# Performance work log

Measured on AMD Instinct MI355X. Metric: run time of the kernel, lower is better.

Reference implementation:

```python
"""Hybrid chunk-causal streaming-encoder trunk: DEPTH layers of
[adaLN-modulated RMSNorm -> three parallel token mixers (forgetting attention,
multi-head latent attention, stick-breaking attention) -> per-branch projection
to D_MODEL -> per-channel sigmoid-gated merge -> output projection -> gated residual]
followed by [adaLN-modulated RMSNorm -> SwiGLU FFN -> gated residual], then a final RMSNorm.

Inputs:  x (BATCH, SEQ, D_MODEL) float32, c (BATCH, D_MODEL) float32,
         positions (BATCH, SEQ) int32 absolute frame indices, plus per-layer weights.
Output:  (BATCH, SEQ, D_MODEL).
"""
import jax, jax.numpy as jnp
from jax import lax
import numpy as np

D_MODEL = 1024
BATCH = 8
SEQ = 4096
DEPTH = 2

CHUNK = 64
Q_BLOCK = 128
EPS = 1e-6
HEAD_DIM = 64
FOX_HEADS = 8
FOX_W = FOX_HEADS * HEAD_DIM
SB_HEADS = 8
SB_W = SB_HEADS * HEAD_DIM
MLA_HEADS = 8
MLA_Q_RANK = 384
MLA_KV_RANK = 256
MLA_NOPE = 64
MLA_ROPE = 32
MLA_V = 64
MLA_W = MLA_HEADS * MLA_V
ROPE_BASE = 10000.0
N_BRANCH = 3
D_FF = -(-8 * D_MODEL // (3 * 256)) * 256

SPLIT_WIDTHS = (3 * FOX_W, FOX_HEADS, MLA_Q_RANK, MLA_KV_RANK, MLA_ROPE, 3 * SB_W, N_BRANCH * D_MODEL)
IN_WIDTH = int(sum(SPLIT_WIDTHS))
SPLIT_POINTS = [int(p) for p in np.cumsum(SPLIT_WIDTHS)[:-1]]


def rms_norm(x, g):
    xf = x.astype(jnp.float32)
    y = xf * lax.rsqrt(jnp.mean(xf * xf, axis=-1, keepdims=True) + EPS)
    return (y * g.astype(jnp.float32)).astype(x.dtype)


def rope_tables(positions, dim):
    half = dim // 2
    inv = ROPE_BASE ** (-jnp.arange(half, dtype=jnp.float32) / half)
    ang = positions.astype(jnp.float32)[..., None] * inv
    return jnp.cos(ang), jnp.sin(ang)


def apply_rope(x, cos, sin):
    x1, x2 = jnp.split(x.astype(jnp.float32), 2, axis=-1)
    out = jnp.concatenate([x1 * cos - x2 * sin, x1 * sin + x2 * cos], axis=-1)
    return out.astype(x.dtype)


def to_heads(t, n_heads):
    b, s, w = t.shape
    return t.reshape(b, s, n_heads, w // n_heads).transpose(0, 2, 1, 3)


def merge_heads(t):
    b, h, s, d = t.shape
    return t.transpose(0, 2, 1, 3).reshape(b, s, h * d)


def to_blocks(t):
    b, h, s = t.shape[:3]
    t = t.reshape((b, h, s // Q_BLOCK, Q_BLOCK) + t.shape[3:])
    return jnp.moveaxis(t, 2, 0)


def from_blocks(t):
    nb, b, h, qb = t.shape[:4]
    return jnp.moveaxis(t, 0, 2).reshape((b, h, nb * qb) + t.shape[4:])


def fox_attention(q, k, v, log_f):
    s = q.shape[2]
    scale = q.shape[-1] ** -0.5
    cum = jnp.cumsum(log_f, axis=-1)
    kpos = jnp.arange(s)
    starts = jnp.arange(s // Q_BLOCK) * Q_BLOCK

    def block(args):
        qb, fq, start = args
        qpos = start + jnp.arange(Q_BLOCK)
        logits = jnp.einsum('bhqd,bhkd->bhqk', qb, k, preferred_element_type=jnp.float32) * scale
        logits = logits + fq[..., None] - cum[..., None, :]
        logits = jnp.where(kpos[None, :] <= qpos[:, None], logits, -jnp.inf)
        p = jax.nn.softmax(logits, axis=-1)
        return jnp.einsum('bhqk,bhkd->bhqd', p.astype(v.dtype), v)

    return from_blocks(lax.map(block, (to_blocks(q), to_blocks(cum), starts)))


def mla_attention(q_nope, q_rope, k_nope, k_rope, v):
    s = q_nope.shape[2]
    scale = (MLA_NOPE + MLA_ROPE) ** -0.5
    kchunk = jnp.arange(s) // CHUNK
    starts = jnp.arange(s // Q_BLOCK) * Q_BLOCK

    def block(args):
        qn, qr, start = args
        qchunk = (start + jnp.arange(Q_BLOCK)) // CHUNK
        logits = (jnp.einsum('bhqn,bhkn->bhqk', qn, k_nope, preferred_element_type=jnp.float32)
                  + jnp.einsum('bhqr,bkr->bhqk', qr, k_rope, preferred_element_type=jnp.float32)) * scale
        logits = jnp.where(kchunk[None, :] <= qchunk[:, None], logits, -jnp.inf)
        p = jax.nn.softmax(logits, axis=-1)
        return jnp.einsum('bhqk,bhkv->bhqv', p.astype(v.dtype), v)

    return from_blocks(lax.map(block, (to_blocks(q_nope), to_blocks(q_rope), starts)))


def stick_breaking_attention(q, k, v):
    s = q.shape[2]
    scale = q.shape[-1] ** -0.5
    kpos = jnp.arange(s)
    starts = jnp.arange(s // Q_BLOCK) * Q_BLOCK

    def block(args):
        qb, start = args
        qpos = start + jnp.arange(Q_BLOCK)
        mask = kpos[None, :] < qpos[:, None]
        z = jnp.einsum('bhqd,bhkd->bhqk', qb, k, preferred_element_type=jnp.float32) * scale
        log_beta = jax.nn.log_sigmoid(z)
        log_keep = jnp.where(mask, jax.nn.log_sigmoid(-z), 0.0)
        suffix = lax.cumsum(log_keep, axis=3, reverse=True) - log_keep
        a = jnp.where(mask, jnp.exp(log_beta + suffix), 0.0)
        return jnp.einsum('bhqk,bhkd->bhqd', a.astype(v.dtype), v)

    return from_blocks(lax.map(block, (to_blocks(q), starts)))


def setup_inputs(seed: int = 0) -> dict:
    key = jax.random.key(seed)
    ks = jax.random.split(key, 24)

    def nrm(k, shape, fan_in, gain=1.0):
        return jax.random.normal(k, shape, jnp.float32) * (gain * fan_in ** -0.5)

    def gain(k, shape):
        return 1.0 + 0.1 * jax.random.normal(k, shape, jnp.float32)

    x = jax.random.normal(ks[0], (BATCH, SEQ, D_MODEL), jnp.float32)
    c = jax.random.normal(ks[1], (BATCH, D_MODEL), jnp.float32)
    offs = jax.random.randint(ks[2], (BATCH, 1), 0, 10000, dtype=jnp.int32)
    positions = jnp.arange(SEQ, dtype=jnp.int32)[None, :] + offs
    return {
        "x": x,
        "c": c,
        "positions": positions,
        "g_mix": gain(ks[3], (DEPTH, D_MODEL)),
        "w_ada": nrm(ks[4], (DEPTH, D_MODEL, 6 * D_MODEL), D_MODEL, 0.5),
        "b_ada": 0.01 * jax.random.normal(ks[5], (DEPTH, 6 * D_MODEL), jnp.float32),
        "w_in": nrm(ks[6], (DEPTH, D_MODEL, IN_WIDTH), D_MODEL),
        "b_fox_f": jax.random.uniform(ks[7], (DEPTH, FOX_HEADS), jnp.float32, 1.0, 5.0),
        "g_mla_q": gain(ks[8], (DEPTH, MLA_Q_RANK)),
        "w_mla_uq": nrm(ks[9], (DEPTH, MLA_Q_RANK, MLA_HEADS * (MLA_NOPE + MLA_ROPE)), MLA_Q_RANK),
        "g_mla_kv": gain(ks[10], (DEPTH, MLA_KV_RANK)),
        "w_mla_ukv": nrm(ks[11], (DEPTH, MLA_KV_RANK, MLA_HEADS * (MLA_NOPE + MLA_V)), MLA_KV_RANK),
        "w_o_fox": nrm(ks[12], (DEPTH, FOX_W, D_MODEL), FOX_W),
        "w_o_mla": nrm(ks[13], (DEPTH, MLA_W, D_MODEL), MLA_W),
        "w_o_sb": nrm(ks[14], (DEPTH, SB_W, D_MODEL), SB_W),
        "w_out": nrm(ks[15], (DEPTH, D_MODEL, D_MODEL), D_MODEL),
        "g_ffn": gain(ks[16], (DEPTH, D_MODEL)),
        "w_ffn_gate": nrm(ks[17], (DEPTH, D_MODEL, D_FF), D_MODEL),
        "w_ffn_up": nrm(ks[18], (DEPTH, D_MODEL, D_FF), D_MODEL),
        "w_ffn_down": nrm(ks[19], (DEPTH, D_FF, D_MODEL), D_FF),
        "g_final": gain(ks[20], (D_MODEL,)),
    }


def reference(x, c, positions, g_mix, w_ada, b_ada, w_in, b_fox_f, g_mla_q, w_mla_uq, g_mla_kv,
              w_mla_ukv, w_o_fox, w_o_mla, w_o_sb, w_out, g_ffn, w_ffn_gate, w_ffn_up, w_ffn_down,
              g_final):
    b, s, d = x.shape
    cos, sin = rope_tables(positions, MLA_ROPE)
    cond = jax.nn.silu(c)
    for l in range(DEPTH):
        mod = (cond @ w_ada[l] + b_ada[l]).reshape(b, 6, d)
        sh_a, sc_a, gt_a, sh_f, sc_f, gt_f = [mod[:, i, None, :] for i in range(6)]

        u = rms_norm(x, g_mix[l]) * (1 + sc_a) + sh_a
        proj = u @ w_in[l]
        fox_qkv, fox_f, mla_ql, mla_kvl, mla_kr, sb_qkv, gate_logit = jnp.split(proj, SPLIT_POINTS, axis=-1)

        fq, fk, fv = [to_heads(t, FOX_HEADS) for t in jnp.split(fox_qkv, 3, axis=-1)]
        log_f = jax.nn.log_sigmoid((fox_f + b_fox_f[l]).astype(jnp.float32)).transpose(0, 2, 1)
        y_fox = merge_heads(fox_attention(fq, fk, fv, log_f))

        cq = rms_norm(mla_ql, g_mla_q[l])
        q = to_heads(cq @ w_mla_uq[l], MLA_HEADS)
        q_nope = q[..., :MLA_NOPE]
        q_rope = apply_rope(q[..., MLA_NOPE:], cos[:, None], sin[:, None])
        ckv = rms_norm(mla_kvl, g_mla_kv[l])
        kv = to_heads(ckv @ w_mla_ukv[l], MLA_HEADS)
        k_nope, mla_v = kv[..., :MLA_NOPE], kv[..., MLA_NOPE:]
        k_rope = apply_rope(mla_kr, cos, sin)
        y_mla = merge_heads(mla_attention(q_nope, q_rope, k_nope, k_rope, mla_v))

        sq, sk, sv = [to_heads(t, SB_HEADS) for t in jnp.split(sb_qkv, 3, axis=-1)]
        y_sb = merge_heads(stick_breaking_attention(sq, sk, sv))

        g = jax.nn.sigmoid(gate_logit.astype(jnp.float32)).astype(x.dtype).reshape(b, s, N_BRANCH, d)
        merged = (g[:, :, 0] * (y_fox @ w_o_fox[l])
                  + g[:, :, 1] * (y_mla @ w_o_mla[l])
                  + g[:, :, 2] * (y_sb @ w_o_sb[l]))
        x = x + gt_a * (merged @ w_out[l])

        u = rms_norm(x, g_ffn[l]) * (1 + sc_f) + sh_f
        h = jax.nn.silu(u @ w_ffn_gate[l]) * (u @ w_ffn_up[l])
        x = x + gt_f * (h @ w_ffn_down[l])
    return rms_norm(x, g_final)
```

## Files before the change

### kernel.hip

```cpp
#include <hip/hip_runtime.h>
#include <hip/hip_cooperative_groups.h>
#include <cstdint>
#include <cstdio>
namespace cg = cooperative_groups;

#ifndef MEGA
#define MEGA 1
#endif

typedef unsigned short bf16_t;
typedef short bf16x8 __attribute__((ext_vector_type(8)));
typedef float f32x16 __attribute__((ext_vector_type(16)));
typedef float f32x4 __attribute__((ext_vector_type(4)));
typedef unsigned u32x2 __attribute__((ext_vector_type(2)));
#define DI __device__ __forceinline__
typedef unsigned u32x4 __attribute__((ext_vector_type(4)));
#define GLOAD16(dst, ptr) asm volatile("global_load_dwordx4 %0, %1, off" : "=v"(dst) : "v"(ptr))
#define GLOAD4(dst, ptr)  asm volatile("global_load_dword %0, %1, off" : "=v"(dst) : "v"(ptr))
#define MFMA(a, b, c) __builtin_amdgcn_mfma_f32_32x32x16_bf16((a), (b), (c), 0, 0, 0)

namespace pg8 {
#define PG8_LAS __attribute__((address_space(3)))
typedef unsigned short bf16_t;
typedef short bf16x8 __attribute__((ext_vector_type(8)));
typedef float f32x4 __attribute__((ext_vector_type(4)));
typedef unsigned u32x4 __attribute__((ext_vector_type(4)));
constexpr int BM = 256, BK = 64, HALF = 128, HTB = HALF * BK * 2  , STAGE_BYTES = 8 * HTB, NXCD = 8, WGM = 8;

__host__ __device__ __forceinline__ int lds_byte(int r, int c) { const int st = (r >> 4) * 2 + (c >> 5), rr = r & 15, cc = c & 31, ob = rr * 64 + cc * 2; return st * 1024 + (ob ^ (((ob >> 9) & 1) << 5)); }
__host__ __device__ __forceinline__ void stage_rc(int b, int& R, int& C) { const int st = b / 1024, sb = b % 1024, swz = sb ^ (((sb >> 9) & 1) << 5); R = (st >> 1) * 16 + swz / 64; C = (st & 1) * 32 + (swz % 64) / 2; }
__host__ __device__ __forceinline__ int perm32(int rho) { const int n = rho >> 4, i = rho & 15; return 8 * (i >> 2) + 4 * n + (i & 3); }

struct Unit { int pm, pn; };
struct Gemm { const bf16_t* A; const bf16_t* Bt; int M, N, K; };

struct StaticOrder {
    int nM, nN, nwg, G, c;
    __host__ __device__ void init(int M, int N, int G_, int c_) { nM = M / BM; nN = N / BM; nwg = nM * nN; G = G_; c = c_; }
    __host__ __device__ bool next(int i, Unit& u) const {
        const long L = (long)i * G + c; if (L >= nwg) return false;
        int wgid = (int)L; { const int q = nwg / NXCD, r = nwg % NXCD, xcd = wgid % NXCD, off = wgid / NXCD; wgid = (xcd < r ? xcd * (q + 1) : r * (q + 1) + (xcd - r) * q) + off; }
        const int nig = WGM * nN, gid = wgid / nig, fm = gid * WGM, gsz = (nM - fm) < WGM ? (nM - fm) : WGM;
        u.pm = fm + ((wgid % nig) % gsz); u.pn = (wgid % nig) / gsz; return true;
    }
    __device__ __forceinline__ void a_ready(const Unit&) const {}
    __device__ __forceinline__ void done(const Unit&) const {}
};
template <class Epi, class Sched, bool ALIGN_EPI = false, bool SP2 = false>
__device__ __forceinline__ void gemm_phase(PG8_LAS unsigned char* lds, const Gemm g, const Sched& S, const Epi& E) {
    int tid = threadIdx.x; asm volatile("" : "+v"(tid)); const int wid = __builtin_amdgcn_readfirstlane(tid >> 6), lane = tid & 63, wr = wid >> 2, wc = wid & 3, fr = lane & 15, fq = lane >> 4;
    const int K = g.K, nt = K / BK;
    unsigned voffA[2], voffB[2];
#pragma unroll
    for (int i = 0; i < 2; ++i) { int R, C; stage_rc(tid * 16 + i * 8192, R, C); const int Rb = Epi::PERM ? ((R & ~31) + perm32(R & 31)) : R;
        voffA[i] = (unsigned)(R * K + C) * 2u; voffB[i] = (unsigned)(Rb * K + C) * 2u; }
    const size_t kstep = (size_t)(BK * 2);
    const size_t hstep = (size_t)HALF * K * 2;
    const size_t tstep = 2 * hstep;
    const unsigned ldsw = (unsigned)wid * 1024u;
    const int aoff = lds_byte(wr * 64 + fr, fq * 8), boff = lds_byte(wc * 32 + fr, fq * 8);
#define PG8_SA(b, h) (((b) * 2 + (h)) * HTB)
#define PG8_SB(b, h) ((4 + (b) * 2 + (h)) * HTB)
#define PG8_STAGE(bufoff, gbase, voff) do { _Pragma("unroll") for (int _i = 0; _i < 2; ++_i) \
        __builtin_amdgcn_global_load_lds((const unsigned*)((const char*)(gbase) + (voff)[_i]), (PG8_LAS unsigned*)(lds + (bufoff) + ldsw + _i * 8192), 16, 0, 0); } while (0)
#define PG8_LDA(dst, b, h) do { _Pragma("unroll") for (int m = 0; m < 4; ++m) _Pragma("unroll") for (int k = 0; k < 2; ++k) dst[m][k] = *(const PG8_LAS bf16x8*)(lds + PG8_SA(b, h) + aoff + m * 2048 + k * 1024); } while (0)
#define PG8_LDB(dst, b, h) do { _Pragma("unroll") for (int n = 0; n < 2; ++n) _Pragma("unroll") for (int k = 0; k < 2; ++k) dst[n][k] = *(const PG8_LAS bf16x8*)(lds + PG8_SB(b, h) + boff + n * 2048 + k * 1024); } while (0)
#define PG8_MMA(ai, bj, At, Bt) do { __builtin_amdgcn_s_setprio(1); _Pragma("unroll") for (int m = 0; m < 4; ++m) _Pragma("unroll") for (int n = 0; n < 2; ++n) _Pragma("unroll") for (int k = 0; k < 2; ++k) \
        acc[ai][bj][m][n] = __builtin_amdgcn_mfma_f32_16x16x32_bf16(Bt[n][k], At[m][k], acc[ai][bj][m][n], 0, 0, 0); __builtin_amdgcn_s_setprio(0); } while (0)
#define PG8_WAIT_V(n) asm volatile("s_waitcnt vmcnt(" #n ")" ::: "memory")
#define PG8_WAIT_L(n) asm volatile("s_waitcnt lgkmcnt(" #n ")" ::: "memory")
#define PG8_BAR __builtin_amdgcn_s_barrier()
#define PG8_SCHED __builtin_amdgcn_sched_barrier(0)
    Unit cur, nxt; int ui = 0;
    if (!S.next(0, cur)) return;
    f32x4 acc[2][2][4][2];
#pragma unroll
    for (int a = 0; a < 2; ++a)
#pragma unroll
        for (int b = 0; b < 2; ++b)
#pragma unroll
            for (int m = 0; m < 4; ++m)
#pragma unroll
                for (int n = 0; n < 2; ++n) acc[a][b][m][n] = (f32x4){0.f, 0.f, 0.f, 0.f};
    bf16x8 At[4][2], B0[2][2], B1[2][2];
    const char* cA = (const char*)g.A + (size_t)cur.pm * tstep; const char* cB = (const char*)g.Bt + (size_t)cur.pn * tstep;
    S.a_ready(cur);
    if constexpr (SP2) {
        PG8_STAGE(PG8_SB(0, 0), cB, voffB); PG8_STAGE(PG8_SB(0, 1), cB + hstep, voffB); PG8_STAGE(PG8_SA(0, 0), cA, voffA); PG8_STAGE(PG8_SA(0, 1), cA + hstep, voffA);
        if (wr == 1) PG8_BAR;
        PG8_WAIT_V(2); PG8_BAR;
        PG8_STAGE(PG8_SB(1, 0), cB + kstep, voffB); PG8_STAGE(PG8_SA(1, 0), cA + kstep, voffA); PG8_STAGE(PG8_SB(1, 1), cB + hstep + kstep, voffB);
        PG8_WAIT_V(6); PG8_BAR;
    } else {
        PG8_STAGE(PG8_SB(0, 0), cB, voffB); PG8_STAGE(PG8_SA(0, 0), cA, voffA); PG8_STAGE(PG8_SB(0, 1), cB + hstep, voffB); PG8_STAGE(PG8_SA(0, 1), cA + hstep, voffA);
        if (wr == 1) PG8_BAR;
        PG8_WAIT_V(4); PG8_BAR;
        PG8_STAGE(PG8_SB(1, 0), cB + kstep, voffB); PG8_STAGE(PG8_SA(1, 0), cA + kstep, voffA); PG8_STAGE(PG8_SB(1, 1), cB + hstep + kstep, voffB);
        PG8_WAIT_V(6); PG8_BAR;
    }
    for (;;) {
        const bool has_next = S.next(ui + 1, nxt);
// ... 320 lines not shown
DI void tile_decode(int L, int NT, int& mt, int& nt) { const int gsz = 8 * NT; const int grp = L / gsz, wi = L % gsz; mt = grp * 8 + (wi & 7); nt = wi >> 3; }

DI void zero_acc(f32x16 (&acc)[2][2]) {
#pragma unroll
    for (int a = 0; a < 2; ++a)
#pragma unroll
        for (int b = 0; b < 2; ++b)
#pragma unroll
            for (int i = 0; i < 16; ++i) acc[a][b][i] = 0.f;
}

DI void stage_store_128(const f32x16 (&acc)[2][2], bf16_t* dst, int ld, unsigned char* smem) {
    const int tid = tidx(), lane = tid & 63, w = tid >> 6, wm = w >> 1, wn = w & 1, r = lane & 31, hh = lane >> 5;
#pragma unroll
    for (int qi = 0; qi < 2; ++qi) {
        unsigned char* trow = smem + (wn * 64 + qi * 32 + r) * 272 + (wm * 64 + 4 * hh) * 2;
#pragma unroll
        for (int pi = 0; pi < 2; ++pi)
#pragma unroll
            for (int g = 0; g < 4; ++g) {
                u32x2 pk; pk.x = pack_bf16(acc[pi][qi][4 * g], acc[pi][qi][4 * g + 1]); pk.y = pack_bf16(acc[pi][qi][4 * g + 2], acc[pi][qi][4 * g + 3]);
                *(u32x2*)(trow + (pi * 32 + 8 * g) * 2) = pk;
            }
    }
    __syncthreads();
    const int q0 = tid >> 4, x = tid & 15;
#pragma unroll
    for (int j = 0; j < 8; ++j) {
        const uint4 v = *(const uint4*)(smem + (q0 + 16 * j) * 272 + x * 16);
        *(uint4*)(dst + (size_t)(q0 + 16 * j) * ld + x * 8) = v;
    }
    __syncthreads();
}
DI void scale_acc(f32x16 (&acc)[2][2], float sc) {
#pragma unroll
    for (int a = 0; a < 2; ++a)
#pragma unroll
        for (int b = 0; b < 2; ++b)
#pragma unroll
            for (int i = 0; i < 16; ++i) acc[a][b][i] *= sc;
}
DI void scale_acc_q(f32x16 (&acc)[2][2], const float* rs, float sc) {
    const int lane = tidx() & 63, wn = (tidx() >> 6) & 1, r = lane & 31;
#pragma unroll
    for (int qi = 0; qi < 2; ++qi) { const float f = rs[wn * 64 + qi * 32 + r] * sc;
#pragma unroll
        for (int pi = 0; pi < 2; ++pi)
#pragma unroll
            for (int i = 0; i < 16; ++i) acc[pi][qi][i] *= f; }
}
DI void scale_acc_p(f32x16 (&acc)[2][2], const float* rs) {
    const int lane = tidx() & 63, wm = tidx() >> 7, hh = lane >> 5;
#pragma unroll
    for (int pi = 0; pi < 2; ++pi)
#pragma unroll
        for (int g = 0; g < 4; ++g) { const f32x4 f = *(const f32x4*)(rs + wm * 64 + pi * 32 + 8 * g + 4 * hh);
#pragma unroll
            for (int qi = 0; qi < 2; ++qi)
#pragma unroll
                for (int e = 0; e < 4; ++e) acc[pi][qi][4 * g + e] *= f[e]; }
}

DI int map_col(int map, int n) {
    switch (map) {
    case 1:
        if (n < 1536) return n;
        if (n < 3072) return 2216 + (n - 1536);
        if (n < 3456) return 1544 + (n - 3072);
        if (n < 3712) return 1928 + (n - 3456);
        { const int c = n - 3712; if (c < 16) return 2184 + c; if (c < 24) return 1536 + (c - 16); if (c < 32) return -1; if (c < 48) return 2200 + (c - 32); return -1; }
    case 2: return 3752 + n;
    case 3:
        if (n < 512) return (n >> 6) * 96 + (n & 63);
        { const int cc = n - 512, tt = cc >> 7, c7 = cc & 127, wn = c7 >> 6, ni = (c7 >> 5) & 1, c = c7 & 31; const int head = tt * 4 + wn * 2 + (c >> 4); return head * 96 + 64 + ni * 16 + (c & 15); }
    case 4:
        if (n < 512) return (n >> 6) * 128 + (n & 63);
        { const int n2 = n - 512; return (n2 >> 6) * 128 + 64 + (n2 & 63); }
    case 5: return (n >> 5) * 16 + (n & 15);
    default: return n;
    }
}

DI void transpose_tile(const float* __restrict__ src, const float* __restrict__ src2, int ld, int K, bf16_t* __restrict__ dst, int map, const float* __restrict__ kscale, int n0, int k0, float* tile) {
    const int tid = tidx(), tx = tid & 63, ty = tid >> 6;
    const int sc = map_col(map, n0 + tx);
    if (map == 5 && (((n0 + tx) >> 4) & 1)) src = src2;
    const int scc = sc < 0 ? 0 : sc;
    const float* sp = src + (size_t)(k0 + ty) * ld + scc;
    float vals[16];
#pragma unroll
    for (int j = 0; j < 16; ++j) vals[j] = sp[(size_t)(4 * j) * ld];
    if (kscale) {
#pragma unroll
        for (int j = 0; j < 16; ++j) vals[j] *= kscale[k0 + ty + 4 * j];
    }
#pragma unroll
    for (int j = 0; j < 16; ++j) tile[(ty + 4 * j) * 65 + tx] = sc < 0 ? 0.f : vals[j];
    __syncthreads();
    const int n = tid >> 2, kq = (tid & 3) * 16;
    unsigned wv[8];
#pragma unroll
    for (int j = 0; j < 8; ++j) wv[j] = pack_bf16(tile[(kq + 2 * j) * 65 + n], tile[(kq + 2 * j + 1) * 65 + n]);
    uint4* d = (uint4*)(dst + (size_t)(n0 + n) * K + k0 + kq);
// ... 83 lines not shown
        const float* mb = modl + (size_t)b * 6144;
#pragma unroll
        for (int j = 0; j < 4; ++j) {
            const int col = 4 * (lane + 64 * j);
            const f32x4 g4 = *(const f32x4*)(g + col), sc4 = *(const f32x4*)(mb + sc_idx * 1024 + col), sh4 = *(const f32x4*)(mb + sh_idx * 1024 + col);
            float y[4];
#pragma unroll
            for (int e = 0; e < 4; ++e) y[e] = (v[j][e] * rstd) * g4[e] * (1.0f + sc4[e]) + sh4[e];
            u32x2 pk; pk.x = pack_bf16(y[0], y[1]); pk.y = pack_bf16(y[2], y[3]);
            *(u32x2*)(uout + (size_t)row * 1024 + col) = pk;
        }
    }
}
DI void phase_final(KargPtr p) {
    const int lane = tidx() & 63, w = tidx() >> 6;
    for (int row = bidx() * 4 + w; row < T_TOK; row += gdim() * 4) {
        f32x4* xr = (f32x4*)(p->out + (size_t)row * 1024);
        f32x4 v[4]; float ss = 0.f;
#pragma unroll
        for (int j = 0; j < 4; ++j) { v[j] = xr[lane + 64 * j]; ss += v[j][0] * v[j][0] + v[j][1] * v[j][1] + v[j][2] * v[j][2] + v[j][3] * v[j][3]; }
        ss = wave_sum(ss);
        const float rstd = rsqrtf(ss * (1.0f / 1024.0f) + EPS);
#pragma unroll
        for (int j = 0; j < 4; ++j) {
            const f32x4 g4 = *(const f32x4*)(p->g_final + 4 * (lane + 64 * j));
            f32x4 o;
#pragma unroll
            for (int e = 0; e < 4; ++e) o[e] = (v[j][e] * rstd) * g4[e];
            xr[lane + 64 * j] = o;
        }
    }
}

struct EpiInproj {
    static constexpr bool PERM = false, AFTER_DRAIN = false;
    bf16_t* qf; bf16_t* kf; bf16_t* vtf; bf16_t* qs; bf16_t* ks; bf16_t* vts;
    __device__ __forceinline__ void operator()(const pg8::f32x4 (&acc)[2][2][4][2], const pg8::Unit& u, int wr, int wc, int fr, int fq) const {
        const int region = u.pn >> 1, colbase = (u.pn & 1) * 256 + wc * 32 + fq * 4;
        const int row0 = u.pm * 256 + wr * 64 + fr;
        if (region == 2 || region == 5) {
            bf16_t* vt = region == 2 ? vtf : vts;
            const int b = row0 >> 12, s0 = row0 & 4095;
#pragma unroll
            for (int bj = 0; bj < 2; ++bj)
#pragma unroll
                for (int n = 0; n < 2; ++n) {
                    bf16_t* vp = vt + (size_t)(b * 512 + colbase + bj * 128 + n * 16) * SEQ + s0;
#pragma unroll
                    for (int ai = 0; ai < 2; ++ai)
#pragma unroll
                        for (int m = 0; m < 4; ++m)
#pragma unroll
                            for (int j = 0; j < 4; ++j) vp[(size_t)j * SEQ + ai * 128 + m * 16] = f2bf(acc[ai][bj][m][n][j]);
                }
        } else {
            bf16_t* dst = region == 0 ? qf : region == 1 ? kf : region == 3 ? qs : ks;
            const float sc = (region == 0 || region == 3) ? FOX_QS : 1.0f;
#pragma unroll
            for (int ai = 0; ai < 2; ++ai)
#pragma unroll
                for (int m = 0; m < 4; ++m) {
                    bf16_t* rowp = dst + (size_t)(row0 + ai * 128 + m * 16) * 512 + colbase;
#pragma unroll
                    for (int bj = 0; bj < 2; ++bj)
#pragma unroll
                        for (int n = 0; n < 2; ++n) { const pg8::f32x4 v = acc[ai][bj][m][n] * sc; u32x2 pk; pk.x = pack_bf16(v[0], v[1]); pk.y = pack_bf16(v[2], v[3]); *(u32x2*)(rowp + bj * 128 + n * 16) = pk; }
                }
        }
    }
};
struct EpiFfnUp {
    static constexpr bool PERM = false, AFTER_DRAIN = false;
    bf16_t* h;
    __device__ __forceinline__ void operator()(const pg8::f32x4 (&acc)[2][2][4][2], const pg8::Unit& u, int wr, int wc, int fr, int fq) const {
        const int row0 = u.pm * 256 + wr * 64 + fr;
#pragma unroll
        for (int ai = 0; ai < 2; ++ai)
#pragma unroll
            for (int m = 0; m < 4; ++m) {
                bf16_t* rowp = h + (size_t)(row0 + ai * 128 + m * 16) * 2816 + u.pn * 128 + wc * 16 + fq * 4;
#pragma unroll
                for (int bj = 0; bj < 2; ++bj) {
                    const pg8::f32x4 g = acc[ai][bj][m][0], up = acc[ai][bj][m][1];
                    float hv[4];
#pragma unroll
                    for (int j = 0; j < 4; ++j) hv[j] = g[j] * sigmoidf_(g[j]) * up[j];
                    u32x2 pk; pk.x = pack_bf16(hv[0], hv[1]); pk.y = pack_bf16(hv[2], hv[3]);
                    *(u32x2*)(rowp + bj * 64) = pk;
                }
            }
    }
};
struct EpiResidual {
    static constexpr bool PERM = false, AFTER_DRAIN = false;
    const float* xin; float* xout; const float* modl; int gidx;
    __device__ __forceinline__ void operator()(const pg8::f32x4 (&acc)[2][2][4][2], const pg8::Unit& u, int wr, int wc, int fr, int fq) const {
        const int row0 = u.pm * 256 + wr * 64 + fr, b = row0 >> 12;
        const float* gt = modl + (size_t)b * 6144 + gidx * 1024;
#pragma unroll
        for (int bj = 0; bj < 2; ++bj)
#pragma unroll
            for (int n = 0; n < 2; ++n) {
                const int col = u.pn * 256 + bj * 128 + wc * 32 + n * 16 + fq * 4;
                const pg8::f32x4 g4 = *(const pg8::f32x4*)(gt + col);
                pg8::f32x4 xv[2][4];
#pragma unroll
                for (int ai = 0; ai < 2; ++ai)
#pragma unroll
                    for (int m = 0; m < 4; ++m) xv[ai][m] = *(const pg8::f32x4*)(xin + (size_t)(row0 + ai * 128 + m * 16) * 1024 + col);
#pragma unroll
                for (int ai = 0; ai < 2; ++ai)
#pragma unroll
                    for (int m = 0; m < 4; ++m) *(pg8::f32x4*)(xout + (size_t)(row0 + ai * 128 + m * 16) * 1024 + col) = xv[ai][m] + g4 * acc[ai][bj][m][n];
            }
    }
};
template <class Epi>
DI void big_gemm(const bf16_t* A, const bf16_t* Bt, int N, int K, const Epi& E, unsigned char* smem) {
    __syncthreads();
    pg8::StaticOrder S; S.init(T_TOK, N, (int)gridDim.x, (int)blockIdx.x);
    pg8::Gemm g; g.A = A; g.Bt = Bt; g.M = T_TOK; g.N = N; g.K = K;
    pg8::gemm_phase<Epi, pg8::StaticOrder, true, true>((PG8_LAS unsigned char*)smem, g, S, E);
    __syncthreads();
}

DI void phase_inproj(KargPtr p, int l, unsigned char* smem_phys) {
    const bf16_t* W = p->wt + (size_t)l * W_LAYER + W_IN;
    { EpiInproj E; E.qf = p->qf; E.kf = p->kf; E.vtf = p->vtf; E.qs = p->qs; E.ks = p->ks; E.vts = p->vts;
      big_gemm(p->u, W, 3072, 1024, E, smem_phys); }
    unsigned char* smem = smem_phys + vhalf() * VSMEM;
    const int tid = tidx(), lane = tid & 63, w = tid >> 6, wm = w >> 1, wn = w & 1, r = lane & 31, hh = lane >> 5;
    for (int it = 0;; ++it) {
        int mt, a; if (!next_tile(it, 256, 6, mt, a)) break;
        const int m0 = mt * 128, b = m0 >> 12, s0 = m0 & 4095;
        const bf16_t* Au = p->u + (size_t)m0 * 1024;
        const bf16_t* Bw = W + (size_t)(24 + a) * 128 * 1024;
        f32x16 acc[2][2]; zero_acc(acc);
        if (a < 5) {
            gemm_mainloop<64>(Bw, 1024, Au, 1024, 1024, acc, smem);
            stage_store_128(acc, a < 3 ? p->ql + (size_t)m0 * 384 + a * 128 : p->kvl + (size_t)m0 * 256 + (a - 3) * 128, a < 3 ? 384 : 256, smem);
        } else {
            gemm_mainloop<64>(Au, 1024, Bw, 1024, 1024, acc, smem);
            if (wn == 0) {
                const float* __restrict__ rt = p->ropetab; bf16_t* __restrict__ krp = p->kr; float* __restrict__ lfp = p->logf;
                const float bf = (r >= 16 && r < 24) ? p->b_fox_f[l * 8 + (r - 16)] : 0.f;
#pragma unroll
                for (int mi = 0; mi < 2; ++mi) {
                    const int rbase = wm * 64 + mi * 32 + 4 * hh;
#pragma unroll
                    for (int hf = 0; hf < 2; ++hf) {
                        f32x2_t cs[8];
                        if (r < 16) {
#pragma unroll
                            for (int i = 0; i < 8; ++i) cs[i] = *(const f32x2_t*)(rt + 2 * ((m0 + rbase + 8 * ((8 * hf + i) >> 2) + (i & 3)) * 16 + r));
                        }
#pragma unroll
                        for (int i8 = 0; i8 < 8; ++i8) {
                            const int i = 8 * hf + i8;
                            const int row = rbase + 8 * (i >> 2) + (i & 3);
                            const int t = m0 + row;
                            if (r < 16) {
                                const float x1 = acc[mi][0][i], x2 = acc[mi][1][i];
                                krp[t * 32 + r] = f2bf(x1 * cs[i8][0] - x2 * cs[i8][1]);
                                krp[t * 32 + 16 + r] = f2bf(x1 * cs[i8][1] + x2 * cs[i8][0]);
                            } else if (r < 24) {
                                const float f = acc[mi][0][i] + bf;
                                lfp[(b * 8 + (r - 16)) * SEQ + s0 + row] = fminf(f, 0.f) - log1pf(expf(-fabsf(f)));
                            }
                        }
                    }
                }
            }
            __syncthreads(); __syncthreads();
        }
    }
}

DI void phase_mla_up(KargPtr p, int l, unsigned char* smem) {
    const int tid = tidx(), lane = tid & 63, w = tid >> 6, wm = w >> 1, wn = w & 1, r = lane & 31, hh = lane >> 5;
    float* rs = (float*)(smem + 73728);
    const bf16_t* WQ = p->wt + (size_t)l * W_LAYER + W_UQ;
    const bf16_t* WKV = p->wt + (size_t)l * W_LAYER + W_UKV;
    for (int it = 0;; ++it) {
        const int L = it * gdim() + bidx(); if (L >= 3584) break;
        int mt, nt; if (L < 1536) { mt = L / 6; nt = L % 6; } else { mt = (L - 1536) >> 3; nt = 6 + ((L - 1536) & 7); }
        const int m0 = mt * 128, b = m0 >> 12, s0 = m0 & 4095;
        const bool isq = nt < 6;
        const int K = isq ? 384 : 256;
        const bf16_t* A = (isq ? p->ql : p->kvl) + (size_t)m0 * K;
        __syncthreads();
        {
            const int row = tid >> 1, half = tid & 1; const int hk = K >> 1;
            const uint4* ar = (const uint4*)(A + (size_t)row * K + half * hk);
            float ss = 0.f;
#pragma unroll 8
            for (int j = 0; j < (hk >> 3); ++j) {
                const uint4 v = ar[j];
                const unsigned uu[4] = {v.x, v.y, v.z, v.w};
#pragma unroll
                for (int e = 0; e < 4; ++e) { const float lo = __uint_as_float(uu[e] << 16), hi = __uint_as_float(uu[e] & 0xffff0000u); ss += lo * lo + hi * hi; }
            }
            ss += __shfl_xor(ss, 1);
            if (half == 0) rs[row] = rsqrtf(ss / (float)K + EPS);
        }
        __syncthreads();
        f32x16 acc[2][2]; zero_acc(acc);
        if (isq) {
            const bf16_t* Bw = WQ + (size_t)nt * 128 * 384;
// ... 2 lines not shown
                scale_acc_q(acc, rs, MLA_QS);
                stage_store_128(acc, p->qn + (size_t)m0 * 512 + nt * 128, 512, smem);
            } else {
                gemm_mainloop<64>(A, 384, Bw, 384, 384, acc, smem);
                const int tt = nt - 4; const int head = tt * 4 + wn * 2 + (r >> 4), ii = r & 15;
                const float* __restrict__ rt = p->ropetab; bf16_t* __restrict__ qrp = p->qr;
#pragma unroll
                for (int mi = 0; mi < 2; ++mi) {
                    const int rbase = wm * 64 + mi * 32 + 4 * hh;
                    f32x2_t cs[16];
#pragma unroll
                    for (int i = 0; i < 16; ++i) cs[i] = *(const f32x2_t*)(rt + 2 * ((m0 + rbase + 8 * (i >> 2) + (i & 3)) * 16 + ii));
#pragma unroll
                    for (int i = 0; i < 16; ++i) {
                        const int row = rbase + 8 * (i >> 2) + (i & 3);
                        const int t = m0 + row; const float sc = rs[row] * MLA_QS;
                        const float x1 = acc[mi][0][i] * sc, x2 = acc[mi][1][i] * sc;
                        qrp[t * 256 + head * 32 + ii] = f2bf(x1 * cs[i][0] - x2 * cs[i][1]);
                        qrp[t * 256 + head * 32 + 16 + ii] = f2bf(x1 * cs[i][1] + x2 * cs[i][0]);
                    }
                }
                __syncthreads(); __syncthreads();
            }
        } else {
            const int n2 = nt - 6;
            const bf16_t* Bw = WKV + (size_t)n2 * 128 * 256;
            if (n2 < 4) {
                gemm_mainloop<64>(Bw, 256, A, 256, 256, acc, smem);
                scale_acc_q(acc, rs, 1.0f);
                stage_store_128(acc, p->kn + (size_t)m0 * 512 + n2 * 128, 512, smem);
            } else {
                gemm_mainloop<64>(A, 256, Bw, 256, 256, acc, smem);
                scale_acc_p(acc, rs);
                stage_store_128(acc, p->vtm + (size_t)(b * 512 + (n2 - 4) * 128) * SEQ + s0, SEQ, smem);
            }
        }
    }
    __syncthreads();
    float* fs = (float*)smem;
    for (int bh = bidx(); bh < 64; bh += gdim()) {
        const f32x4* src = (const f32x4*)(p->logf + (size_t)bh * SEQ + tid * 16);
        f32x4 v[4];
        float run = 0.f;
#pragma unroll
        for (int j = 0; j < 4; ++j) { v[j] = src[j];
#pragma unroll
            for (int e = 0; e < 4; ++e) { run += v[j][e]; v[j][e] = run; } }
        float incl = run;
#pragma unroll
        for (int o = 1; o < 64; o <<= 1) { const float tv = __shfl_up(incl, o); if (lane >= o) incl += tv; }
        if (lane == 63) fs[w] = incl;
        __syncthreads();
        float pre = incl - run;
        for (int ww = 0; ww < w; ++ww) pre += fs[ww];
        f32x4* dst = (f32x4*)(p->cum + (size_t)bh * SEQ + tid * 16);
#pragma unroll
        for (int j = 0; j < 4; ++j) { f32x4 o;
#pragma unroll
            for (int e = 0; e < 4; ++e) o[e] = v[j][e] + pre; dst[j] = o; }
        __syncthreads();
    }
}

template <int TYPE>
DI void attn_item(KargPtr p, int b, int h, int qb, unsigned char* smem) {
    constexpr int DK = (TYPE == 1) ? 96 : (TYPE == 0 ? 80 : 64), KS = DK / 16, KROWB = (DK + 8) * 2, VROWB = 144;
    constexpr int KBYTES = 64 * KROWB, VBYTES = 64 * VROWB, BUFB = KBYTES + VBYTES + 256;
    const int tid = tidx(), lane = tid & 63, w = tid >> 6, r = lane & 31, hh = lane >> 5;
    const int q0 = qb * 128, qw = q0 + 32 * w, myq = qw + r;
    const size_t tokq = (size_t)b * SEQ + myq;
    unsigned* flags = (unsigned*)(smem - vhalf() * VSMEM + FLAGS_OFF);
    const int w8 = vhalf() * 4 + w;

    bf16x8 qfrag[KS];
    if (TYPE == 1) {
#pragma unroll
        for (int ks = 0; ks < 4; ++ks) qfrag[ks] = *(const bf16x8*)(p->qn + tokq * 512 + h * 64 + ks * 16 + hh * 8);
#pragma unroll
        for (int ks = 4; ks < KS; ++ks) qfrag[ks] = *(const bf16x8*)(p->qr + tokq * 256 + h * 32 + (ks - 4) * 16 + hh * 8);
    } else {
        const bf16_t* qg = (TYPE == 0 ? p->qf : p->qs) + tokq * 512 + h * 64;
#pragma unroll
        for (int ks = 0; ks < 4; ++ks) qfrag[ks] = *(const bf16x8*)(qg + ks * 16 + hh * 8);
        if (TYPE == 0) { const u32x4 one3 = hh == 0 ? (u32x4){0x3F803F80u, 0x00003F80u, 0u, 0u} : (u32x4){0u, 0u, 0u, 0u}; qfrag[KS - 1] = __builtin_bit_cast(bf16x8, one3); }
    }
    const bf16_t* Kg = (TYPE == 0 ? p->kf : TYPE == 1 ? p->kn : p->ks) + (size_t)b * SEQ * 512 + h * 64;
    const bf16_t* Vg = (TYPE == 0 ? p->vtf : TYPE == 1 ? p->vtm : p->vts) + (size_t)(b * 8 + h) * 64 * SEQ;
    const bf16_t* Krg = p->kr + (size_t)b * SEQ * 32;
    const float* cumg = p->cum + (size_t)(b * 8 + h) * SEQ;

    const int ntiles = 2 * qb + 2;
    u32x4 rk0A, rk1A, rv0A, rv1A, rkrA, rk0B, rk1B, rv0B, rv1B, rkrB; float rckA = 0.f, rckB = 0.f;
    rkrA = (u32x4){0u, 0u, 0u, 0u}; rkrB = rkrA;
    const int ldrow = tid >> 3, ldch = tid & 7;
    const int vpos = 16 * (ldch >> 1) + 4 * (ldch & 1);
#define LOAD_TILE(S, KT_) do { \
        const int k0_ = (KT_) * 64; \
        GLOAD16(rk0##S, Kg + (size_t)(k0_ + ldrow) * 512 + ldch * 8); \
        GLOAD16(rk1##S, Kg + (size_t)(k0_ + 32 + ldrow) * 512 + ldch * 8); \
        GLOAD16(rv0##S, Vg + (size_t)ldrow * SEQ + k0_ + ldch * 8); \
        GLOAD16(rv1##S, Vg + (size_t)(32 + ldrow) * SEQ + k0_ + ldch * 8); \
        if (TYPE == 1) GLOAD16(rkr##S, Krg + (size_t)(k0_ + (tid >> 2)) * 32 + (tid & 3) * 8); \
        if (TYPE == 0) GLOAD4(rck##S, cumg + k0_ + (tid & 63)); \
    } while (0)
#define WAIT_ALL(S) asm volatile("s_waitcnt vmcnt(0)" : "+v"(rk0##S), "+v"(rk1##S), "+v"(rv0##S), "+v"(rv1##S), "+v"(rkr##S), "+v"(rck##S))
#define WAIT_OLD(S) do { if (TYPE == 2) asm volatile("s_waitcnt vmcnt(4)" : "+v"(rk0##S), "+v"(rk1##S), "+v"(rv0##S), "+v"(rv1##S), "+v"(rkr##S), "+v"(rck##S)); \
        else asm volatile("s_waitcnt vmcnt(5)" : "+v"(rk0##S), "+v"(rk1##S), "+v"(rv0##S), "+v"(rv1##S), "+v"(rkr##S), "+v"(rck##S)); } while (0)
#define STORE_TILE(S, BUF_) do { \
        unsigned char* kb_ = smem + (BUF_) * BUFB; unsigned char* vb_ = kb_ + KBYTES; \
        *(u32x4*)(kb_ + ldrow * KROWB + ldch * 16) = rk0##S; \
        *(u32x4*)(kb_ + (32 + ldrow) * KROWB + ldch * 16) = rk1##S; \
        { u32x2 lo, hi; lo.x = rv0##S.x; lo.y = rv0##S.y; hi.x = rv0##S.z; hi.y = rv0##S.w; \
          *(u32x2*)(vb_ + ldrow * VROWB + vpos * 2) = lo; *(u32x2*)(vb_ + ldrow * VROWB + (vpos + 8) * 2) = hi; } \
        { u32x2 lo, hi; lo.x = rv1##S.x; lo.y = rv1##S.y; hi.x = rv1##S.z; hi.y = rv1##S.w; \
          *(u32x2*)(vb_ + (32 + ldrow) * VROWB + vpos * 2) = lo; *(u32x2*)(vb_ + (32 + ldrow) * VROWB + (vpos + 8) * 2) = hi; } \
        if (TYPE == 1) *(u32x4*)(kb_ + (tid >> 2) * KROWB + 128 + (tid & 3) * 16) = rkr##S; \
        if (TYPE == 0) { if (tid < 64) { \
            const float c_ = -rck##S * LOG2E; \
            const unsigned h_ = pack_bf16(c_, 0.f) & 0xffffu; const float r1_ = c_ - __uint_as_float(h_ << 16); \
            const unsigned m_ = pack_bf16(r1_, 0.f) & 0xffffu; const float r2_ = r1_ - __uint_as_float(m_ << 16); \
            const unsigned l_ = pack_bf16(r2_, 0.f) & 0xffffu; \
            *(u32x4*)(kb_ + tid * KROWB + 128) = (u32x4){h_ | (m_ << 16), l_, 0u, 0u}; \
            *(u32x4*)(kb_ + tid * KROWB + 144) = (u32x4){0u, 0u, 0u, 0u}; } } \
    } while (0)
#define TILE_OF(J_) ((TYPE == 2) ? (ntiles - 1 - ((J_) < ntiles ? (J_) : ntiles - 1)) : ((J_) < ntiles ? (J_) : ntiles - 1))

    f32x16 o0, o1;
#pragma unroll
    for (int i = 0; i < 16; ++i) { o0[i] = 0.f; o1[i] = 0.f; }
    float m = -1e30f, lsum = 0.f, carry = 0.f;
    bool wdone = false;

    auto compute = [&](const int kt, const int buf) __attribute__((always_inline)) {
        const unsigned char* kb = smem + buf * BUFB; const unsigned char* vb = kb + KBYTES;
// ... 389 lines not shown
```

Before: 5.158 ms.

## Fold in-projection side GEMMs into big GEMM and tile V-transpose layout

Result: no change. 5.153 ms (-0.1%).

```diff
diff --git a/kernel.hip b/kernel.hip
--- a/kernel.hip
+++ b/kernel.hip
@@ -46,7 +46,7 @@
     __device__ __forceinline__ void a_ready(const Unit&) const {}
     __device__ __forceinline__ void done(const Unit&) const {}
 };
-template <class Epi, class Sched, bool ALIGN_EPI = false, bool SP2 = false>
+template <class Epi, class Sched, bool ALIGN_EPI = false, bool SP2 = false, bool NAT = false>
 __device__ __forceinline__ void gemm_phase(PG8_LAS unsigned char* lds, const Gemm g, const Sched& S, const Epi& E) {
     int tid = threadIdx.x; asm volatile("" : "+v"(tid)); const int wid = __builtin_amdgcn_readfirstlane(tid >> 6), lane = tid & 63, wr = wid >> 2, wc = wid & 3, fr = lane & 15, fq = lane >> 4;
     const int K = g.K, nt = K / BK;
@@ -66,7 +66,7 @@
 #define PG8_LDA(dst, b, h) do { _Pragma("unroll") for (int m = 0; m < 4; ++m) _Pragma("unroll") for (int k = 0; k < 2; ++k) dst[m][k] = *(const PG8_LAS bf16x8*)(lds + PG8_SA(b, h) + aoff + m * 2048 + k * 1024); } while (0)
 #define PG8_LDB(dst, b, h) do { _Pragma("unroll") for (int n = 0; n < 2; ++n) _Pragma("unroll") for (int k = 0; k < 2; ++k) dst[n][k] = *(const PG8_LAS bf16x8*)(lds + PG8_SB(b, h) + boff + n * 2048 + k * 1024); } while (0)
 #define PG8_MMA(ai, bj, At, Bt) do { __builtin_amdgcn_s_setprio(1); _Pragma("unroll") for (int m = 0; m < 4; ++m) _Pragma("unroll") for (int n = 0; n < 2; ++n) _Pragma("unroll") for (int k = 0; k < 2; ++k) \
-        acc[ai][bj][m][n] = __builtin_amdgcn_mfma_f32_16x16x32_bf16(Bt[n][k], At[m][k], acc[ai][bj][m][n], 0, 0, 0); __builtin_amdgcn_s_setprio(0); } while (0)
+        acc[ai][bj][m][n] = NAT ? __builtin_amdgcn_mfma_f32_16x16x32_bf16(At[m][k], Bt[n][k], acc[ai][bj][m][n], 0, 0, 0) : __builtin_amdgcn_mfma_f32_16x16x32_bf16(Bt[n][k], At[m][k], acc[ai][bj][m][n], 0, 0, 0); __builtin_amdgcn_s_setprio(0); } while (0)
 #define PG8_WAIT_V(n) asm volatile("s_waitcnt vmcnt(" #n ")" ::: "memory")
 #define PG8_WAIT_L(n) asm volatile("s_waitcnt lgkmcnt(" #n ")" ::: "memory")
 #define PG8_BAR __builtin_amdgcn_s_barrier()
@@ -453,6 +453,29 @@
     }
     __syncthreads();
 }
+DI void stage_store_vt(const f32x16 (&acc)[2][2], bf16_t* vt, int b, int cv0, int s0, unsigned char* smem) {
+    const int tid = tidx(), lane = tid & 63, w = tid >> 6, wm = w >> 1, wn = w & 1, r = lane & 31, hh = lane >> 5;
+#pragma unroll
+    for (int qi = 0; qi < 2; ++qi) {
+        unsigned char* trow = smem + (wn * 64 + qi * 32 + r) * 272 + (wm * 64 + 4 * hh) * 2;
+#pragma unroll
+        for (int pi = 0; pi < 2; ++pi)
+#pragma unroll
+            for (int g = 0; g < 4; ++g) {
+                u32x2 pk; pk.x = pack_bf16(acc[pi][qi][4 * g], acc[pi][qi][4 * g + 1]); pk.y = pack_bf16(acc[pi][qi][4 * g + 2], acc[pi][qi][4 * g + 3]);
+                *(u32x2*)(trow + (pi * 32 + 8 * g) * 2) = pk;
+            }
+    }
+    __syncthreads();
+    const int q0 = tid >> 4, x = tid & 15;
+#pragma unroll
+    for (int j = 0; j < 8; ++j) {
+        const int cv = cv0 + q0 + 16 * j, sq = s0 + 8 * x;
+        const uint4 v = *(const uint4*)(smem + (q0 + 16 * j) * 272 + x * 16);
+        *(uint4*)(vt + (size_t)(b * 8 + (cv >> 6)) * SEQ * 64 + (size_t)(sq >> 6) * 4096 + (cv & 63) * 64 + (sq & 63)) = v;
+    }
+    __syncthreads();
+}
 DI void scale_acc(f32x16 (&acc)[2][2], float sc) {
 #pragma unroll
     for (int a = 0; a < 2; ++a)
@@ -485,11 +508,14 @@
 DI int map_col(int map, int n) {
     switch (map) {
     case 1:
-        if (n < 1536) return n;
-        if (n < 3072) return 2216 + (n - 1536);
-        if (n < 3456) return 1544 + (n - 3072);
-        if (n < 3712) return 1928 + (n - 3456);
-        { const int c = n - 3712; if (c < 16) return 2184 + c; if (c < 24) return 1536 + (c - 16); if (c < 32) return -1; if (c < 48) return 2200 + (c - 32); return -1; }
+        if (n < 1024) return n;
+        if (n < 2048) return 2216 + (n - 1024);
+        if (n < 2432) return 1544 + (n - 2048);
+        if (n < 2688) return 1928 + (n - 2432);
+        if (n < 2816) { const int c = n - 2688; if (c < 16) return 2184 + c; if (c < 32) return 2200 + (c - 16); if (c < 40) return 1536 + (c - 32); return -1; }
+        if (n < 3328) return 1024 + (n - 2816);
+        if (n < 3840) return 3240 + (n - 3328);
+        return -1;
     case 2: return 3752 + n;
     case 3:
         if (n < 512) return (n >> 6) * 96 + (n & 63);
@@ -639,41 +665,80 @@
     }
 }
 
-struct EpiInproj {
+struct EpiInprojA {
     static constexpr bool PERM = false, AFTER_DRAIN = false;
-    bf16_t* qf; bf16_t* kf; bf16_t* vtf; bf16_t* qs; bf16_t* ks; bf16_t* vts;
+    bf16_t* qf; bf16_t* kf; bf16_t* qs; bf16_t* ks; bf16_t* ql; bf16_t* kvl; bf16_t* kr; float* logf; const float* ropetab; const float* bfox;
     __device__ __forceinline__ void operator()(const pg8::f32x4 (&acc)[2][2][4][2], const pg8::Unit& u, int wr, int wc, int fr, int fq) const {
-        const int region = u.pn >> 1, colbase = (u.pn & 1) * 256 + wc * 32 + fq * 4;
         const int row0 = u.pm * 256 + wr * 64 + fr;
-        if (region == 2 || region == 5) {
-            bf16_t* vt = region == 2 ? vtf : vts;
-            const int b = row0 >> 12, s0 = row0 & 4095;
-#pragma unroll
-            for (int bj = 0; bj < 2; ++bj)
-#pragma unroll
-                for (int n = 0; n < 2; ++n) {
-                    bf16_t* vp = vt + (size_t)(b * 512 + colbase + bj * 128 + n * 16) * SEQ + s0;
-#pragma unroll
-                    for (int ai = 0; ai < 2; ++ai)
-#pragma unroll
-                        for (int m = 0; m < 4; ++m)
-#pragma unroll
-                            for (int j = 0; j < 4; ++j) vp[(size_t)j * SEQ + ai * 128 + m * 16] = f2bf(acc[ai][bj][m][n][j]);
-                }
-        } else {
-            bf16_t* dst = region == 0 ? qf : region == 1 ? kf : region == 3 ? qs : ks;
-            const float sc = (region == 0 || region == 3) ? FOX_QS : 1.0f;
-#pragma unroll
-            for (int ai = 0; ai < 2; ++ai)
-#pragma unroll
-                for (int m = 0; m < 4; ++m) {
-                    bf16_t* rowp = dst + (size_t)(row0 + ai * 128 + m * 16) * 512 + colbase;
-#pragma unroll
-                    for (int bj = 0; bj < 2; ++bj)
-#pragma unroll
-                        for (int n = 0; n < 2; ++n) { const pg8::f32x4 v = acc[ai][bj][m][n] * sc; u32x2 pk; pk.x = pack_bf16(v[0], v[1]); pk.y = pack_bf16(v[2], v[3]); *(u32x2*)(rowp + bj * 128 + n * 16) = pk; }
-                }
+        const int cw = wc * 32 + fq * 4;
+#pragma unroll
+        for (int bj = 0; bj < 2; ++bj) {
+            bf16_t* dst; int ld; float sc = 1.0f; bool special = false;
+            if (u.pn < 8) { const int region = u.pn >> 1; dst = (region == 0 ? qf : region == 1 ? kf : region == 2 ? qs : ks) + (u.pn & 1) * 256 + bj * 128; ld = 512; if (region == 0 || region == 2) sc = FOX_QS; }
+            else if (u.pn == 8) { dst = ql + bj * 128; ld = 384; }
+            else if (u.pn == 9) { if (bj == 0) { dst = ql + 256; ld = 384; } else { dst = kvl; ld = 256; } }
+            else { dst = kvl + 128; ld = 256; special = (bj == 1); }
+            if (!special) {
+#pragma unroll
+                for (int ai = 0; ai < 2; ++ai)
+#pragma unroll
+                    for (int m = 0; m < 4; ++m) {
+                        bf16_t* rowp = dst + (size_t)(row0 + ai * 128 + m * 16) * ld + cw;
+#pragma unroll
+                        for (int n = 0; n < 2; ++n) { const pg8::f32x4 v = acc[ai][bj][m][n] * sc; u32x2 pk; pk.x = pack_bf16(v[0], v[1]); pk.y = pack_bf16(v[2], v[3]); *(u32x2*)(rowp + n * 16) = pk; }
+                    }
+            } else if (wc == 0) {
+#pragma unroll
+                for (int ai = 0; ai < 2; ++ai)
+#pragma unroll
+                    for (int m = 0; m < 4; ++m) {
+                        const int t = row0 + ai * 128 + m * 16;
+                        const pg8::f32x4 x1 = acc[ai][1][m][0], x2 = acc[ai][1][m][1];
+                        const pg8::f32x4 ca = *(const pg8::f32x4*)(ropetab + 2 * (t * 16 + fq * 4)), cb = *(const pg8::f32x4*)(ropetab + 2 * (t * 16 + fq * 4) + 4);
+                        const float co[4] = {ca[0], ca[2], cb[0], cb[2]}, si[4] = {ca[1], ca[3], cb[1], cb[3]};
+                        float o1[4], o2[4];
+#pragma unroll
+                        for (int j = 0; j < 4; ++j) { o1[j] = x1[j] * co[j] - x2[j] * si[j]; o2[j] = x1[j] * si[j] + x2[j] * co[j]; }
+                        u32x2 p1, p2; p1.x = pack_bf16(o1[0], o1[1]); p1.y = pack_bf16(o1[2], o1[3]); p2.x = pack_bf16(o2[0], o2[1]); p2.y = pack_bf16(o2[2], o2[3]);
+                        *(u32x2*)(kr + (size_t)t * 32 + fq * 4) = p1;
+                        *(u32x2*)(kr + (size_t)t * 32 + 16 + fq * 4) = p2;
+                    }
+            } else if (wc == 1 && fq < 2) {
+#pragma unroll
+                for (int ai = 0; ai < 2; ++ai)
+#pragma unroll
+                    for (int m = 0; m < 4; ++m) {
+                        const int t = row0 + ai * 128 + m * 16, b = t >> 12, sq = t & 4095;
+#pragma unroll
+                        for (int j = 0; j < 4; ++j) {
+                            const int head = fq * 4 + j;
+                            const float f = acc[ai][1][m][0][j] + bfox[head];
+                            logf[(size_t)(b * 8 + head) * SEQ + sq] = fminf(f, 0.f) - log1pf(expf(-fabsf(f)));
+                        }
+                    }
+            }
         }
+    }
+};
+struct EpiInprojV {
+    static constexpr bool PERM = false, AFTER_DRAIN = false;
+    bf16_t* vtf; bf16_t* vts;
+    __device__ __forceinline__ void operator()(const pg8::f32x4 (&acc)[2][2][4][2], const pg8::Unit& u, int wr, int wc, int fr, int fq) const {
+        bf16_t* vt = u.pn < 2 ? vtf : vts;
+        const int row0 = u.pm * 256 + wr * 64 + fq * 4, b = row0 >> 12, s0 = row0 & 4095;
+        const int cv0 = (u.pn & 1) * 256 + wc * 32 + fr;
+#pragma unroll
+        for (int bj = 0; bj < 2; ++bj)
+#pragma unroll
+            for (int n = 0; n < 2; ++n) {
+                const int cv = cv0 + bj * 128 + n * 16;
+                bf16_t* vp = vt + (size_t)(b * 8 + (cv >> 6)) * SEQ * 64 + (cv & 63) * 64;
+#pragma unroll
+                for (int ai = 0; ai < 2; ++ai)
+#pragma unroll
+                    for (int m = 0; m < 4; ++m) { const int sq = s0 + ai * 128 + m * 16; const pg8::f32x4 v = acc[ai][bj][m][n]; u32x2 pk; pk.x = pack_bf16(v[0], v[1]); pk.y = pack_bf16(v[2], v[3]);
+                        *(u32x2*)(vp + (size_t)(sq >> 6) * 4096 + (sq & 63)) = pk; }
+            }
     }
 };
 struct EpiFfnUp {
@@ -722,65 +787,21 @@
             }
     }
 };
-template <class Epi>
+template <class Epi, bool NAT = false>
 DI void big_gemm(const bf16_t* A, const bf16_t* Bt, int N, int K, const Epi& E, unsigned char* smem) {
     __syncthreads();
     pg8::StaticOrder S; S.init(T_TOK, N, (int)gridDim.x, (int)blockIdx.x);
     pg8::Gemm g; g.A = A; g.Bt = Bt; g.M = T_TOK; g.N = N; g.K = K;
-    pg8::gemm_phase<Epi, pg8::StaticOrder, true, true>((PG8_LAS unsigned char*)smem, g, S, E);
+    pg8::gemm_phase<Epi, pg8::StaticOrder, true, true, NAT>((PG8_LAS unsigned char*)smem, g, S, E);
     __syncthreads();
 }
 
 DI void phase_inproj(KargPtr p, int l, unsigned char* smem_phys) {
     const bf16_t* W = p->wt + (size_t)l * W_LAYER + W_IN;
-    { EpiInproj E; E.qf = p->qf; E.kf = p->kf; E.vtf = p->vtf; E.qs = p->qs; E.ks = p->ks; E.vts = p->vts;
-      big_gemm(p->u, W, 3072, 1024, E, smem_phys); }
-    unsigned char* smem = smem_phys + vhalf() * VSMEM;
-    const int tid = tidx(), lane = tid & 63, w = tid >> 6, wm = w >> 1, wn = w & 1, r = lane & 31, hh = lane >> 5;
-    for (int it = 0;; ++it) {
-        int mt, a; if (!next_tile(it, 256, 6, mt, a)) break;
-        const int m0 = mt * 128, b = m0 >> 12, s0 = m0 & 4095;
-        const bf16_t* Au = p->u + (size_t)m0 * 1024;
-        const bf16_t* Bw = W + (size_t)(24 + a) * 128 * 1024;
-        f32x16 acc[2][2]; zero_acc(acc);
-        if (a < 5) {
-            gemm_mainloop<64>(Bw, 1024, Au, 1024, 1024, acc, smem);
-            stage_store_128(acc, a < 3 ? p->ql + (size_t)m0 * 384 + a * 128 : p->kvl + (size_t)m0 * 256 + (a - 3) * 128, a < 3 ? 384 : 256, smem);
-        } else {
-            gemm_mainloop<64>(Au, 1024, Bw, 1024, 1024, acc, smem);
-            if (wn == 0) {
-                const float* __restrict__ rt = p->ropetab; bf16_t* __restrict__ krp = p->kr; float* __restrict__ lfp = p->logf;
-                const float bf = (r >= 16 && r < 24) ? p->b_fox_f[l * 8 + (r - 16)] : 0.f;
-#pragma unroll
-                for (int mi = 0; mi < 2; ++mi) {
-                    const int rbase = wm * 64 + mi * 32 + 4 * hh;
-#pragma unroll
-                    for (int hf = 0; hf < 2; ++hf) {
-                        f32x2_t cs[8];
-                        if (r < 16) {
-#pragma unroll
-                            for (int i = 0; i < 8; ++i) cs[i] = *(const f32x2_t*)(rt + 2 * ((m0 + rbase + 8 * ((8 * hf + i) >> 2) + (i & 3)) * 16 + r));
-                        }
-#pragma unroll
-                        for (int i8 = 0; i8 < 8; ++i8) {
-                            const int i = 8 * hf + i8;
-                            const int row = rbase + 8 * (i >> 2) + (i & 3);
-                            const int t = m0 + row;
-                            if (r < 16) {
-                                const float x1 = acc[mi][0][i], x2 = acc[mi][1][i];
-                                krp[t * 32 + r] = f2bf(x1 * cs[i8][0] - x2 * cs[i8][1]);
-                                krp[t * 32 + 16 + r] = f2bf(x1 * cs[i8][1] + x2 * cs[i8][0]);
-                            } else if (r < 24) {
-                                const float f = acc[mi][0][i] + bf;
-                                lfp[(b * 8 + (r - 16)) * SEQ + s0 + row] = fminf(f, 0.f) - log1pf(expf(-fabsf(f)));
-                            }
-                        }
-                    }
-                }
-            }
-            __syncthreads(); __syncthreads();
-        }
-    }
+    { EpiInprojA E; E.qf = p->qf; E.kf = p->kf; E.qs = p->qs; E.ks = p->ks; E.ql = p->ql; E.kvl = p->kvl; E.kr = p->kr; E.logf = p->logf; E.ropetab = p->ropetab; E.bfox = p->b_fox_f + l * 8;
+      big_gemm<EpiInprojA, false>(p->u, W, 2816, 1024, E, smem_phys); }
+    { EpiInprojV E; E.vtf = p->vtf; E.vts = p->vts;
+      big_gemm<EpiInprojV, true>(p->u, W + (size_t)2816 * 1024, 1024, 1024, E, smem_phys); }
 }
 
 DI void phase_mla_up(KargPtr p, int l, unsigned char* smem) {
@@ -849,7 +870,7 @@
             } else {
                 gemm_mainloop<64>(A, 256, Bw, 256, 256, acc, smem);
                 scale_acc_p(acc, rs);
-                stage_store_128(acc, p->vtm + (size_t)(b * 512 + (n2 - 4) * 128) * SEQ + s0, SEQ, smem);
+                stage_store_vt(acc, p->vtm, b, (n2 - 4) * 128, s0, smem);
             }
         }
     }
@@ -915,8 +936,8 @@
         const int k0_ = (KT_) * 64; \
         GLOAD16(rk0##S, Kg + (size_t)(k0_ + ldrow) * 512 + ldch * 8); \
         GLOAD16(rk1##S, Kg + (size_t)(k0_ + 32 + ldrow) * 512 + ldch * 8); \
-        GLOAD16(rv0##S, Vg + (size_t)ldrow * SEQ + k0_ + ldch * 8); \
-        GLOAD16(rv1##S, Vg + (size_t)(32 + ldrow) * SEQ + k0_ + ldch * 8); \
+        GLOAD16(rv0##S, Vg + (size_t)k0_ * 64 + ldrow * 64 + ldch * 8); \
+        GLOAD16(rv1##S, Vg + (size_t)k0_ * 64 + (32 + ldrow) * 64 + ldch * 8); \
         if (TYPE == 1) GLOAD16(rkr##S, Krg + (size_t)(k0_ + (tid >> 2)) * 32 + (tid & 3) * 8); \
         if (TYPE == 0) GLOAD4(rck##S, cumg + k0_ + (tid & 63)); \
     } while (0)
```
